# Kernel optimization log

Hardware: AMD Instinct MI355X
Metric: run time of the kernel (lower is better)

## Reference

```python
import math
import jax
import jax.numpy as jnp
from jax import lax

D_MODEL = 2048
BATCH = 2
SEQ = 4096
DEPTH = 4
DEC_BATCH = 32
DEC_SEQ = 4
PAST_LEN = 16384

N_BRANCH = 4
BRANCH_WIDTH = D_MODEL // 2
GLA_HEADS = 4
GLA_QK = BRANCH_WIDTH // 2
GLA_V = BRANCH_WIDTH
GLA_DK = GLA_QK // GLA_HEADS
GLA_DV = GLA_V // GLA_HEADS
GLA_GATE_RANK = 16
GLA_TAU = 16.0
GLA_CHUNK = 64
SWA_HEAD_DIM = 64
SWA_Q_HEADS = BRANCH_WIDTH // SWA_HEAD_DIM
SWA_KV_HEADS = 2
WINDOW = 128
SWA_BLOCK = 128
RWKV_HEAD = 64
RWKV_HEADS = BRANCH_WIDTH // RWKV_HEAD
RWKV_DECAY_RANK = 64
RWKV_A_RANK = 64
RWKV_GATE_RANK = 128
RWKV_SIZES = (BRANCH_WIDTH, BRANCH_WIDTH, BRANCH_WIDTH, RWKV_DECAY_RANK, RWKV_A_RANK, RWKV_GATE_RANK)
RWKV_COLS = 3 * BRANCH_WIDTH + RWKV_DECAY_RANK + RWKV_A_RANK + RWKV_GATE_RANK
MEM_TOKENS = 256
MEM_HEADS = 4
MEM_HEAD_DIM = BRANCH_WIDTH // MEM_HEADS
D_FF = -(-8 * D_MODEL // (3 * 256)) * 256
DEEPNORM_ALPHA = (2 * DEPTH) ** 0.25
DEEPNORM_BETA = (8 * DEPTH) ** -0.25
NEG = -1e30
IN_SIZES = (GLA_QK, GLA_QK, GLA_V, GLA_V, GLA_GATE_RANK,
            SWA_Q_HEADS * SWA_HEAD_DIM, SWA_KV_HEADS * SWA_HEAD_DIM, SWA_KV_HEADS * SWA_HEAD_DIM,
            RWKV_COLS, MEM_HEADS * MEM_HEAD_DIM, N_BRANCH * D_MODEL)


def _split(u, sizes):
    pts, acc = [], 0
    for s in sizes[:-1]:
        acc += s
        pts.append(acc)
    return jnp.split(u, pts, axis=-1)


def _heads(t, h):
    return t.reshape(t.shape[:-1] + (h, t.shape[-1] // h))


def layer_norm(x, g, b, eps=1e-5):
    xf = x.astype(jnp.float32)
    mu = xf.mean(-1, keepdims=True)
    var = jnp.mean(jnp.square(xf - mu), -1, keepdims=True)
    return ((xf - mu) * lax.rsqrt(var + eps) * g + b).astype(x.dtype)


def head_norm(o, g, b, eps):
    of = o.astype(jnp.float32)
    mu = of.mean(-1, keepdims=True)
    var = jnp.mean(jnp.square(of - mu), -1, keepdims=True)
    n = (of - mu) * lax.rsqrt(var + eps)
    return n.reshape(o.shape[:-2] + (-1,)) * g + b


def alibi_slopes():
    return 2.0 ** (-8.0 * jnp.arange(1, SWA_Q_HEADS + 1, dtype=jnp.float32) / SWA_Q_HEADS)


def sink_softmax(s, sink):
    m = jnp.maximum(s.max(-1, keepdims=True), sink)
    p = jnp.exp(s - m)
    return p / (p.sum(-1, keepdims=True) + jnp.exp(sink - m))


def gla_chunked(q, k, v, log_a, s0):
    B, L, H, _ = q.shape
    C = math.gcd(GLA_CHUNK, L)
    n = L // C

    def to_chunks(t):
        return t.reshape(B, n, C, H, t.shape[-1]).transpose(1, 0, 3, 2, 4)

    causal = jnp.tril(jnp.ones((C, C), dtype=bool))

    def step(S, inp):
        qi, ki, vi, ai = inp
        b = jnp.cumsum(ai, axis=-2)
        q_dec = qi * jnp.exp(b)
        att = jnp.einsum('bhtk,bhsk->bhts', q_dec, ki * jnp.exp(-b))
        att = jnp.where(causal, att, 0.0)
        o = jnp.einsum('bhts,bhsv->bhtv', att, vi) + jnp.einsum('bhtk,bhkv->bhtv', q_dec, S)
        b_last = b[:, :, -1:, :]
        S = (jnp.exp(b_last[:, :, 0, :])[..., None] * S
             + jnp.einsum('bhsk,bhsv->bhkv', ki * jnp.exp(b_last - b), vi))
        return S, o

    S, o = lax.scan(step, s0, (to_chunks(q), to_chunks(k), to_chunks(v), to_chunks(log_a)))
    return o.transpose(1, 0, 3, 2, 4).reshape(B, L, H, v.shape[-1]), S


def swa_banded(q, k, v, sinks):
    B, L, HQ, D = q.shape
    KV = k.shape[2]
    G = HQ // KV
    T = SWA_BLOCK
    nb = L // T
    qb = q.reshape(B, nb, T, KV, G, D)

    def with_prev(t):
        tb = t.reshape(B, nb, T, KV, D)
        prev = jnp.concatenate([jnp.zeros_like(tb[:, :1]), tb[:, :-1]], axis=1)
        return jnp.concatenate([prev, tb], axis=2)

    k2, v2 = with_prev(k), with_prev(v)
    s = jnp.einsum('bntkgd,bnskd->bnkgts', qb, k2).astype(jnp.float32) * SWA_HEAD_DIM ** -0.5
    dist = T + jnp.arange(T)[:, None] - jnp.arange(2 * T)[None, :]
    valid = (dist >= 0) & (dist <= WINDOW)
    valid = valid[None] & ((jnp.arange(nb) > 0)[:, None, None] | (jnp.arange(2 * T) >= T)[None, None, :])
    slopes = alibi_slopes().reshape(KV, G, 1, 1)
    s = jnp.where(valid[None, :, None, None], s - slopes * dist, NEG)
    p = sink_softmax(s, sinks.astype(jnp.float32).reshape(KV, G, 1, 1))
    o = jnp.einsum('bnkgts,bnskd->bntkgd', p.astype(v.dtype), v2)
    return o.reshape(B, L, HQ, D)


def swa_with_buffer(q, k, v, kbuf, vbuf, sinks):
    B, L, HQ, D = q.shape
    KV = k.shape[2]
    G = HQ // KV
    W = kbuf.shape[1]
    kc = jnp.concatenate([kbuf.astype(k.dtype), k], axis=1)
    vc = jnp.concatenate([vbuf.astype(v.dtype), v], axis=1)
    s = jnp.einsum('btkgd,bskd->bkgts', q.reshape(B, L, KV, G, D), kc).astype(jnp.float32) * SWA_HEAD_DIM ** -0.5
    dist = W + jnp.arange(L)[:, None] - jnp.arange(W + L)[None, :]
    valid = (dist >= 0) & (dist <= WINDOW)
    slopes = alibi_slopes().reshape(KV, G, 1, 1)
    s = jnp.where(valid, s - slopes * dist, NEG)
    p = sink_softmax(s, sinks.astype(jnp.float32).reshape(KV, G, 1, 1))
    o = jnp.einsum('bkgts,bskd->btkgd', p.astype(v.dtype), vc).reshape(B, L, HQ, D)
    return o, kc[:, L:], vc[:, L:]


def rwkv7_scan(r, w, k, v, kk, a, s0):
    def step(S, inp):
        rt, wt, kt, vt, kkt, at = inp
        S = (S * wt[:, :, None, :]
             - jnp.einsum('bhvk,bhk->bhv', S, kkt)[..., None] * (kkt * at)[:, :, None, :]
             + vt[..., None] * kt[:, :, None, :])
        return S, jnp.einsum('bhvk,bhk->bhv', S, rt)

    xs = tuple(t.transpose(1, 0, 2, 3) for t in (r, w, k, v, kk, a))
    S, y = lax.scan(step, s0, xs)
    return y.transpose(1, 0, 2, 3), S


def rwkv7_branch(ru, prev, s0, p):
    B, L, _ = ru.shape
    f32 = jnp.float32
    shifted = jnp.concatenate([prev.astype(ru.dtype), ru[:, :-1]], axis=1)
    xm = (ru + (shifted - ru) * p['rwkv_mu']).astype(f32)
    r, k, v, wd, ad, gd = _split(xm, RWKV_SIZES)
    log_w = -jax.nn.softplus(-(p['rwkv_w0'] + jnp.tanh(wd) @ p['rwkv_w2'])) - 0.5
    decay = jnp.exp(-jnp.exp(log_w))
    a = jax.nn.sigmoid(p['rwkv_a0'] + ad @ p['rwkv_a2'])
    g = jax.nn.sigmoid(gd) @ p['rwkv_g2']
    kk = _heads(k * p['rwkv_k_k'], RWKV_HEADS)
    kk = kk / jnp.maximum(jnp.sqrt(jnp.sum(kk * kk, axis=-1, keepdims=True)), 1e-12)
    k = k * (1.0 + (a - 1.0) * p['rwkv_k_a'])
    rh, kh, vh, ah, wh = (_heads(t, RWKV_HEADS) for t in (r, k, v, a, decay))
    y, S = rwkv7_scan(rh, wh, kh, vh, kk, ah, s0.astype(f32))
    y = head_norm(y, p['rwkv_ln_g'], p['rwkv_ln_b'], 64e-5)
    bonus = (jnp.sum(rh * kh * p['rwkv_r_k'], axis=-1, keepdims=True) * vh).reshape(B, L, BRANCH_WIDTH)
    out = (y + bonus) * g
    return out.astype(ru.dtype), S.astype(s0.dtype), ru[:, -1:]


def mem_attend(q, mk, mv):
    s = jnp.einsum('bthd,bmhd->bhtm', q, mk.astype(q.dtype)).astype(jnp.float32) * MEM_HEAD_DIM ** -0.5
    pr = jax.nn.softmax(s, axis=-1)
    return jnp.einsum('bhtm,bmhd->bthd', pr.astype(q.dtype), mv.astype(q.dtype))


def trunk_layer(h, p, mem_k, mem_v, gla_s0, rwkv_s0, rwkv_prev, swa_kbuf, swa_vbuf):
    B, L, _ = h.shape
    f32 = jnp.float32
    u = h @ p['w_in']
    gq, gk, gv, gr, ga, sq, sk, sv, ru, mq, gpre = _split(u, IN_SIZES)

    log_a = jax.nn.log_sigmoid((ga @ p['gla_a_up'] + p['gla_a_b']).astype(f32)) / GLA_TAU
    o_a, gla_s = gla_chunked(_heads(gq, GLA_HEADS).astype(f32) * GLA_DK ** -0.5,
                             _heads(gk, GLA_HEADS).astype(f32),
                             _heads(gv, GLA_HEADS).astype(f32),
                             _heads(log_a, GLA_HEADS), gla_s0.astype(f32))
    o_a = (head_norm(o_a, p['gla_norm_g'], p['gla_norm_b'], 1e-5) * jax.nn.silu(gr.astype(f32))).astype(h.dtype)

    q_b = _heads(sq, SWA_Q_HEADS)
    k_b = _heads(sk, SWA_KV_HEADS)
    v_b = _heads(sv, SWA_KV_HEADS)
    if swa_kbuf is None:
        o_b = swa_banded(q_b, k_b, v_b, p['swa_sinks'])
        new_kbuf, new_vbuf = k_b[:, L - WINDOW:], v_b[:, L - WINDOW:]
    else:
        o_b, new_kbuf, new_vbuf = swa_with_buffer(q_b, k_b, v_b, swa_kbuf, swa_vbuf, p['swa_sinks'])
    o_b = o_b.reshape(B, L, BRANCH_WIDTH).astype(h.dtype)

    o_c, rwkv_s, rwkv_last = rwkv7_branch(ru, rwkv_prev, rwkv_s0, p)

    o_m = mem_attend(_heads(mq, MEM_HEADS), mem_k, mem_v).reshape(B, L, BRANCH_WIDTH).astype(h.dtype)

    branches = jnp.stack([o_a, o_b, o_c.astype(h.dtype), o_m], axis=2)
    gate = jax.nn.sigmoid(gpre.reshape(B, L, N_BRANCH, D_MODEL) + p['gate_b'])
    merged = jnp.einsum('btnd,btnd->btd', gate, jnp.einsum('btnw,nwd->btnd', branches, p['w_branch']))
    x = layer_norm(DEEPNORM_ALPHA * h + merged @ p['w_out'], p['ln1_g'], p['ln1_b'])

    gg, uu = jnp.split(x @ p['w_gu'], 2, axis=-1)
    x = layer_norm(DEEPNORM_ALPHA * x + (jax.nn.silu(gg) * uu) @ p['w_down'], p['ln2_g'], p['ln2_b'])
    return x, new_kbuf, new_vbuf, gla_s, rwkv_s, rwkv_last


def setup_inputs(seed: int = 0) -> dict:
    key = jax.random.key(seed)
# ... rest of the reference not shown
```

## Files before the change

kernel.hip:

```cpp
#include <hip/hip_runtime.h>
#include <cstdio>
#include <cstdint>
#include <cstring>

#define LAS __attribute__((address_space(3)))
typedef unsigned short bf16_t;
typedef short bf16x8 __attribute__((ext_vector_type(8)));
typedef float f32x4 __attribute__((ext_vector_type(4)));
typedef float f32x2 __attribute__((ext_vector_type(2)));
typedef unsigned u32x4 __attribute__((ext_vector_type(4)));
typedef unsigned u32x2 __attribute__((ext_vector_type(2)));

constexpr int DM = 2048, NL = 4;
constexpr int PB = 2, PS = 4096, MP = PB * PS;
constexpr int SB = 32, SS = 4, MS = SB * SS;
constexpr int MT = MP + MS;
constexpr int MPAD = 8448;
constexpr int NIN = 16912, NINP = 17152;
constexpr int U_GQ = 0, U_GK = 512, U_GV = 1024, U_GR = 2048, U_GA = 3072, U_SQ = 3328, U_SK = 4352, U_SV = 4480, U_RU = 4608, U_MQ = 7936, U_GP = 8960;
constexpr int RWC = 3328, BW = 1024, DFF = 5632, MEMT = 256;
constexpr float ALPHA = 1.681792830507429f;

constexpr size_t O_YP = 0;
constexpr size_t O_YS = O_YP + (size_t)MP * DM;
// ... 1138 lines not shown
            for (int j = 0; j < 64; ++j) S[j] = p[j]; }
        else {
#pragma unroll
            for (int j = 0; j < 64; ++j) S[j] = 0.f; }
        const float lg = lng[h * 64 + lane], lb = lnb[h * 64 + lane];
        for (int t = 0; t < L; ++t) {
            const size_t base = (size_t)(row0 + t) * BW + h * 64; const float v = V[base + lane];
            float d = 0.f;
#pragma unroll
            for (int j = 0; j < 64; ++j) d += S[j] * KK[base + j];
            float y = 0.f;
#pragma unroll
            for (int j = 0; j < 64; ++j) { S[j] = S[j] * WD[base + j] - d * BV[base + j] + v * K2[base + j]; y += S[j] * R[base + j]; }
            const float mean = wave_sum(y) * (1.0f / 64.0f), dy = y - mean, var = wave_sum(dy * dy) * (1.0f / 64.0f);
            const float yn = dy * rsqrtf(var + 64e-5f) * lg + lb;
            OB[base + lane] = f2bf((yn + BON[base + lane]) * G[base + lane]);
        }
        float* op = (sq < PB ? outP + (((size_t)sq * 16 + h) * 64 + lane) * 64 : outS + (((size_t)(sq - PB) * 16 + h) * 64 + lane) * 64);
#pragma unroll
        for (int j = 0; j < 64; ++j) op[j] = S[j];
    }
}
__device__ __forceinline__ void ph_rwkv_scan2(const Ctx& c, int boff, const float* __restrict__ RW, const float* __restrict__ s0, const float* __restrict__ lng, const float* __restrict__ lnb, bf16_t* __restrict__ OB,
                                              float* __restrict__ outP, float* __restrict__ outS) {
    LAS float* opb = (LAS float*)c.lds;
    LAS float* yb = opb + 2 * 16 * 384;
    const int tid = c.tid, lane = c.lane, w = c.wave, rl = lane >> 3, cg = lane & 7, vrow = w * 8 + rl;
    const float* G = RW + 6 * (size_t)MPAD * BW; const float* BON = RW + 7 * (size_t)MPAD * BW;
    for (int u = (c.bid - boff + c.G) % c.G; u < (PB + SB) * 16; u += c.G) {
        const int sq = u >> 4, h = u & 15;
        int row0, L; seq_info(sq, row0, L);
        float S[8];
        if (sq >= PB) { const float* p = s0 + (((size_t)(sq - PB) * 16 + h) * 64 + vrow) * 64 + cg * 8;
#pragma unroll
            for (int j = 0; j < 8; ++j) S[j] = p[j]; }
        else {
#pragma unroll
            for (int j = 0; j < 8; ++j) S[j] = 0.f; }
        const float lg = lng[h * 64 + lane], lb = lnb[h * 64 + lane];
        const int nb = (L + 15) >> 4;
#define RW_STAGE(bi_) do { const int t0_ = (bi_) * 16, nT_ = (L - t0_) < 16 ? (L - t0_) : 16; LAS float* dst_ = opb + ((bi_) & 1) * 16 * 384; \
        for (int idx = tid; idx < nT_ * 96; idx += 512) { const int t = idx / 96, rem = idx - t * 96, slot = rem >> 4, c4 = rem & 15; \
            const int arr = slot == 0 ? 1 : slot == 1 ? 4 : slot == 2 ? 5 : slot == 3 ? 2 : slot == 4 ? 0 : 3; \
            *(LAS f32x4*)(dst_ + t * 384 + slot * 64 + c4 * 4) = *(const f32x4*)(RW + (size_t)arr * MPAD * BW + (size_t)(row0 + t0_ + t) * BW + h * 64 + c4 * 4); } } while (0)
        RW_STAGE(0);
        for (int bi = 0; bi < nb; ++bi) {
            __syncthreads();
            if (bi + 1 < nb) RW_STAGE(bi + 1);
            const int t0 = bi * 16, nT = (L - t0) < 16 ? (L - t0) : 16; const LAS float* src = opb + (bi & 1) * 16 * 384;
            for (int tt = 0; tt < nT; ++tt) {
                const LAS float* b = src + tt * 384 + cg * 8;
                const f32x4 w0 = *(const LAS f32x4*)(b), w1 = *(const LAS f32x4*)(b + 4), k0 = *(const LAS f32x4*)(b + 64), k1 = *(const LAS f32x4*)(b + 68);
                const f32x4 b0 = *(const LAS f32x4*)(b + 128), b1 = *(const LAS f32x4*)(b + 132), q0 = *(const LAS f32x4*)(b + 192), q1 = *(const LAS f32x4*)(b + 196);
                const f32x4 r0 = *(const LAS f32x4*)(b + 256), r1 = *(const LAS f32x4*)(b + 260); const float v = src[tt * 384 + 320 + vrow];
                float d = (S[0] * k0[0] + S[1] * k0[1]) + (S[2] * k0[2] + S[3] * k0[3]) + (S[4] * k1[0] + S[5] * k1[1]) + (S[6] * k1[2] + S[7] * k1[3]);
                d += __shfl_xor(d, 1, 64); d += __shfl_xor(d, 2, 64); d += __shfl_xor(d, 4, 64);
                float y = 0.f;
#pragma unroll
                for (int j = 0; j < 4; ++j) { S[j] = S[j] * w0[j] - d * b0[j] + v * q0[j]; y += S[j] * r0[j]; S[4 + j] = S[4 + j] * w1[j] - d * b1[j] + v * q1[j]; y += S[4 + j] * r1[j]; }
                y += __shfl_xor(y, 1, 64); y += __shfl_xor(y, 2, 64); y += __shfl_xor(y, 4, 64);
                if (cg == 0) yb[tt * 64 + vrow] = y;
            }
            __syncthreads();
            for (int tt = w; tt < nT; tt += 8) {
                const float y = yb[tt * 64 + lane]; const float mean = wave_sum(y) * (1.0f / 64.0f), dy = y - mean, var = wave_sum(dy * dy) * (1.0f / 64.0f);
                const float yn = dy * rsqrtf(var + 64e-5f) * lg + lb; const size_t o = (size_t)(row0 + t0 + tt) * BW + h * 64 + lane;
                OB[o] = f2bf((yn + BON[o]) * G[o]);
            }
        }
#undef RW_STAGE
        float* op = (sq < PB ? outP + (((size_t)sq * 16 + h) * 64 + vrow) * 64 : outS + (((size_t)(sq - PB) * 16 + h) * 64 + vrow) * 64) + cg * 8;
#pragma unroll
        for (int j = 0; j < 8; ++j) op[j] = S[j];
        __syncthreads();
    }
}
constexpr int RS_SLOTS = 8, RS_SLOT_B = RB_EL * 2;
__device__ __forceinline__ void ph_rwkv_seq(const Ctx& c, int boff, const bf16_t* __restrict__ RB, const float* __restrict__ s0, float* __restrict__ outP, float* __restrict__ outS, bf16_t* __restrict__ OB) {
    const int lane = c.lane, r = lane & 15, q = lane >> 4, w = c.wave;
    LAS unsigned char* ring = c.lds;
    const int side = c.bid < 32 ? c.bid : c.bid - 64, nside = c.G - 64;
    for (int u = (c.bid >= boff && c.bid < boff + 32) ? c.bid - boff : ((c.bid < 32 || c.bid >= 96) ? 32 + side : (PB + SB) * 16); u < (PB + SB) * 16; u = u < 32 ? (PB + SB) * 16 : u + nside) {
        const int sq = u >> 4, h = u & 15;
        int nch, ch0, row0, ntok; const float* sp = nullptr; float* op;
        if (sq < PB) { nch = 256; ch0 = (sq * 16 + h) * 256; row0 = sq * PS; ntok = 16; op = outP + (size_t)(sq * 16 + h) * 4096; }
        else { nch = 1; ch0 = PB * 16 * 256 + (sq - PB) * 16 + h; row0 = MP + (sq - PB) * SS; ntok = SS; sp = s0 + (size_t)((sq - PB) * 16 + h) * 4096; op = outS + (size_t)((sq - PB) * 16 + h) * 4096; }
        if (w >= 4) {
            const int lw = w - 4, p0 = lw < 2 ? lw * 5 : 10 + (lw - 2) * 4, np = lw < 2 ? 5 : 4;
#define RS_ISSUE(ci_) do { const int cc_ = (ci_) < nch ? (ci_) : nch - 1; const char* g_ = (const char*)(RB + (size_t)(ch0 + cc_) * RB_EL) + p0 * 1024 + lane * 16; \
            LAS unsigned char* d_ = ring + ((ci_) % RS_SLOTS) * RS_SLOT_B + p0 * 1024; \
            _Pragma("unroll") for (int p_ = 0; p_ < 5; ++p_) if (p_ < np) __builtin_amdgcn_global_load_lds((const unsigned*)(g_ + p_ * 1024), (LAS unsigned*)(d_ + p_ * 1024), 16, 0, 0); } while (0)
            for (int ci = 0; ci < RS_SLOTS - 1; ++ci) RS_ISSUE(ci);
            if (lw < 2) asm volatile("s_waitcnt vmcnt(30)" ::: "memory"); else asm volatile("s_waitcnt vmcnt(24)" ::: "memory");
            __builtin_amdgcn_s_barrier();
            for (int ci = 0; ci < nch; ++ci) {
                RS_ISSUE(ci + RS_SLOTS - 1);
                if (lw < 2) asm volatile("s_waitcnt vmcnt(30)" ::: "memory"); else asm volatile("s_waitcnt vmcnt(24)" ::: "memory");
                __builtin_amdgcn_s_barrier();
            }
#undef RS_ISSUE
            asm volatile("s_waitcnt vmcnt(0)" ::: "memory");
        } else {
            const int vb = w; f32x4 acc[4];
#pragma unroll
            for (int kb = 0; kb < 4; ++kb) acc[kb] = sp ? *(const f32x4*)(sp + (size_t)(vb * 16 + r) * 64 + kb * 16 + q * 4) : (f32x4){0.f, 0.f, 0.f, 0.f};
            const bf16x8 zfrag = (bf16x8){0, 0, 0, 0, 0, 0, 0, 0};
            __builtin_amdgcn_s_barrier();
            for (int ci = 0; ci < nch; ++ci) {
                const LAS bf16_t* blob = (const LAS bf16_t*)(ring + (ci % RS_SLOTS) * RS_SLOT_B);
                bf16x8 mf[4][2], khf[4], qpf[2];
#pragma unroll
                for (int kb = 0; kb < 4; ++kb) { mf[kb][0] = *(const LAS bf16x8*)(blob + (kb * 16 + r) * 72 + q * 8); mf[kb][1] = *(const LAS bf16x8*)(blob + (kb * 16 + r) * 72 + 32 + q * 8);
                    khf[kb] = q < 2 ? *(const LAS bf16x8*)(blob + RB_KHP + (kb * 16 + r) * 24 + q * 8) : zfrag; }
                qpf[0] = *(const LAS bf16x8*)(blob + RB_QP + r * 72 + q * 8); qpf[1] = *(const LAS bf16x8*)(blob + RB_QP + r * 72 + 32 + q * 8);
                const bf16x8 vt = q < 2 ? *(const LAS bf16x8*)(blob + RB_VT + (vb * 16 + r) * 24 + q * 8) : zfrag;
                const bf16x8 ep = q < 2 ? *(const LAS bf16x8*)(blob + RB_EP + r * 24 + q * 8) : zfrag;
                const bf16x8 t0 = pack_acc(acc[0], acc[1]), t1 = pack_acc(acc[2], acc[3]);
                __builtin_amdgcn_sched_barrier(0);
#pragma unroll
                for (int kb = 0; kb < 4; ++kb) acc[kb] = mma16(mf[kb][0], t0, (f32x4){0.f, 0.f, 0.f, 0.f});
#pragma unroll
                for (int kb = 0; kb < 4; ++kb) acc[kb] = mma16(mf[kb][1], t1, acc[kb]);
#pragma unroll
                for (int kb = 0; kb < 4; ++kb) acc[kb] = mma16(khf[kb], vt, acc[kb]);
                f32x4 y = mma16(t0, qpf[0], (f32x4){0.f, 0.f, 0.f, 0.f}); y = mma16(t1, qpf[1], y); y = mma16(vt, ep, y);
                if (r < ntok) { u32x2 o; o.x = pk2(y[0], y[1]); o.y = pk2(y[2], y[3]); *(u32x2*)(OB + (size_t)(row0 + ci * 16 + r) * BW + h * 64 + vb * 16 + q * 4) = o; }
                asm volatile("s_waitcnt lgkmcnt(0)" ::: "memory");
                __builtin_amdgcn_s_barrier();
            }
#pragma unroll
            for (int kb = 0; kb < 4; ++kb) *(f32x4*)(op + (size_t)(vb * 16 + r) * 64 + kb * 16 + q * 4) = acc[kb];
        }
        __syncthreads();
    }
}
__device__ __forceinline__ void ph_rwkv_fin(const Ctx& c, const float* __restrict__ RW, const float* __restrict__ lng, const float* __restrict__ lnb, const bf16_t* __restrict__ RAW, bf16_t* __restrict__ OB) {
    const int lane = c.lane; const float* G = RW + 6 * (size_t)MPAD * BW; const float* BON = RW + 7 * (size_t)MPAD * BW;
    for (int i = c.bid * 8 + c.wave; i < MT * 4; i += c.G * 8) {
        const int row = i >> 2, cc = (i & 3) * 256 + lane * 4; const size_t o = (size_t)row * BW + cc; bf16_t* p = OB + o;
        const u32x2 raw = *(const u32x2*)(RAW + o); float x[4] = {__uint_as_float(raw.x << 16), __uint_as_float(raw.x & 0xffff0000u), __uint_as_float(raw.y << 16), __uint_as_float(raw.y & 0xffff0000u)};
        float s = (x[0] + x[1]) + (x[2] + x[3]); s += __shfl_xor(s, 1, 64); s += __shfl_xor(s, 2, 64); s += __shfl_xor(s, 4, 64); s += __shfl_xor(s, 8, 64);
        const float mean = s * (1.0f / 64.0f); float qq = 0.f;
#pragma unroll
        for (int j = 0; j < 4; ++j) { const float d = x[j] - mean; qq += d * d; }
        qq += __shfl_xor(qq, 1, 64); qq += __shfl_xor(qq, 2, 64); qq += __shfl_xor(qq, 4, 64); qq += __shfl_xor(qq, 8, 64);
        const float rstd = rsqrtf(qq * (1.0f / 64.0f) + 64e-5f);
        const f32x4 gg = *(const f32x4*)(lng + cc), bb = *(const f32x4*)(lnb + cc), bo = *(const f32x4*)(BON + o), gt = *(const f32x4*)(G + o); float ov[4];
#pragma unroll
        for (int j = 0; j < 4; ++j) ov[j] = ((x[j] - mean) * rstd * gg[j] + bb[j] + bo[j]) * gt[j];
        u32x2 oo; oo.x = pk2(ov[0], ov[1]); oo.y = pk2(ov[2], ov[3]); *(u32x2*)p = oo;
    }
}

__device__ __forceinline__ void ph_memattn_sample(const Ctx& c, const bf16_t* __restrict__ U, const float* __restrict__ mk, const float* __restrict__ mv, bf16_t* __restrict__ OB) {
    LAS float* qs = (LAS float*)c.lds; LAS float* ps = qs + 2 * 4 * 256;
    const int hh = c.tid >> 8, vt = c.tid & 255, lane = c.lane;
    for (int u = c.bid; u < SB * 2; u += c.G) {
        const int sq = u >> 1, h = (u & 1) * 2 + hh;
#pragma unroll
        for (int t = 0; t < 4; ++t) qs[(hh * 4 + t) * 256 + vt] = bf2f(U[(size_t)(MP + sq * SS + t) * NINP + U_MQ + h * 256 + vt]) * 0.0625f;
        __syncthreads();
        { const float* kr = mk + (((size_t)sq * MEMT + vt) * 4 + h) * 256; float s[4] = {0.f, 0.f, 0.f, 0.f};
            for (int d = 0; d < 256; d += 4) { const f32x4 kv = *(const f32x4*)(kr + d);
#pragma unroll
                for (int t = 0; t < 4; ++t) { const LAS float* qq = qs + (hh * 4 + t) * 256 + d; s[t] += kv[0] * qq[0] + kv[1] * qq[1] + kv[2] * qq[2] + kv[3] * qq[3]; } }
#pragma unroll
            for (int t = 0; t < 4; ++t) ps[(hh * 4 + t) * 256 + vt] = s[t]; }
        __syncthreads();
        { LAS float* pr = ps + c.wave * 256; float x[4]; float mx = -3.0e38f;
#pragma unroll
            for (int j = 0; j < 4; ++j) { x[j] = pr[lane + 64 * j]; mx = fmaxf(mx, x[j]); }
            mx = wave_max(mx); float s = 0.f;
#pragma unroll
            for (int j = 0; j < 4; ++j) { x[j] = __expf(x[j] - mx); s += x[j]; }
            const float inv = 1.0f / wave_sum(s);
#pragma unroll
            for (int j = 0; j < 4; ++j) pr[lane + 64 * j] = x[j] * inv; }
        __syncthreads();
        { float o[4] = {0.f, 0.f, 0.f, 0.f}; const float* vr = mv + ((size_t)sq * MEMT * 4 + h) * 256 + vt;
            for (int m = 0; m < MEMT; ++m) { const float vv = vr[(size_t)m * 1024];
#pragma unroll
                for (int t = 0; t < 4; ++t) o[t] += ps[(hh * 4 + t) * 256 + m] * vv; }
#pragma unroll
            for (int t = 0; t < 4; ++t) OB[(size_t)(MP + sq * SS + t) * BW + h * 256 + vt] = f2bf(o[t]); }
        __syncthreads();
    }
}

template <int K, int LDA, int LDB> __device__ __forceinline__ void skinny_pair(const Ctx& c, const bf16_t* __restrict__ A, const bf16_t* __restrict__ B0, const bf16_t* __restrict__ B1, f32x4 (&out)[2], int rot) {
    LAS f32x4* red = (LAS f32x4*)c.lds;
    const int lane = c.lane, r = lane & 15, q = lane >> 4, w = c.wave;
    constexpr int KS = K / 8;
    const bf16_t* ap = A + (size_t)r * LDA + w * KS + q * 8; const bf16_t* b0 = B0 + (size_t)r * LDB + w * KS + q * 8; const bf16_t* b1 = B1 + (size_t)r * LDB + w * KS + q * 8;
    f32x4 acc[2][8];
#pragma unroll
    for (int n = 0; n < 2; ++n)
#pragma unroll
        for (int m = 0; m < 8; ++m) acc[n][m] = (f32x4){0.f, 0.f, 0.f, 0.f};
    int kk = (int)((unsigned)rot % (unsigned)(KS / 32));
#pragma unroll 2
    for (int it = 0; it < KS / 32; ++it) { const int ks = kk; kk = kk + 1 == KS / 32 ? 0 : kk + 1;
        const bf16x8 f0 = *(const bf16x8*)(b0 + ks * 32), f1 = *(const bf16x8*)(b1 + ks * 32); bf16x8 af[8];
#pragma unroll
        for (int m = 0; m < 8; ++m) af[m] = *(const bf16x8*)(ap + (size_t)(m * 16) * LDA + ks * 32);
        __builtin_amdgcn_sched_barrier(0);
#pragma unroll
        for (int m = 0; m < 8; ++m) { acc[0][m] = mma16(f0, af[m], acc[0][m]); acc[1][m] = mma16(f1, af[m], acc[1][m]); } }
    __syncthreads();
#pragma unroll
    for (int n = 0; n < 2; ++n)
#pragma unroll
        for (int m = 0; m < 8; ++m) red[(w * 16 + n * 8 + m) * 64 + lane] = acc[n][m];
    __syncthreads();
#pragma unroll
    for (int n = 0; n < 2; ++n) { f32x4 s = red[(n * 8 + w) * 64 + lane];
#pragma unroll
        for (int ww = 1; ww < 8; ++ww) s += red[(ww * 16 + n * 8 + w) * 64 + lane];
        out[n] = s; }
}
template <int K, int LDA, int LDB> __device__ __forceinline__ f32x4 skinny_one(const Ctx& c, const bf16_t* __restrict__ A, const bf16_t* __restrict__ B0, int rot) {
    LAS f32x4* red = (LAS f32x4*)c.lds;
    const int lane = c.lane, r = lane & 15, q = lane >> 4, w = c.wave;
    constexpr int KS = K / 8, NK = KS / 32;
    const bf16_t* ap = A + (size_t)r * LDA + w * KS + q * 8; const bf16_t* b0 = B0 + (size_t)r * LDB + w * KS + q * 8;
    f32x4 acc[8];
#pragma unroll
    for (int m = 0; m < 8; ++m) acc[m] = (f32x4){0.f, 0.f, 0.f, 0.f};
    int kk = (int)((unsigned)rot % (unsigned)NK);
#pragma unroll 4
    for (int it = 0; it < NK; ++it) { const int ks = kk; kk = kk + 1 == NK ? 0 : kk + 1;
        const bf16x8 f0 = *(const bf16x8*)(b0 + ks * 32); bf16x8 af[8];
#pragma unroll
        for (int m = 0; m < 8; ++m) af[m] = *(const bf16x8*)(ap + (size_t)(m * 16) * LDA + ks * 32);
        __builtin_amdgcn_sched_barrier(0);
#pragma unroll
        for (int m = 0; m < 8; ++m) acc[m] = mma16(f0, af[m], acc[m]); }
    __syncthreads();
#pragma unroll
    for (int m = 0; m < 8; ++m) red[(w * 8 + m) * 64 + lane] = acc[m];
    __syncthreads();
    f32x4 s = red[w * 64 + lane];
#pragma unroll
    for (int ww = 1; ww < 8; ++ww) s += red[(ww * 8 + w) * 64 + lane];
    return s;
}
__device__ __forceinline__ u32x2 pk4(const f32x4 v) { u32x2 o; o.x = pk2(v[0], v[1]); o.y = pk2(v[2], v[3]); return o; }
#define SKINNY_LOOP(total_) for (int s = c.bid - base; s >= 0 && s < (total_); s += ncu)
__device__ __forceinline__ void ph_sk_in(const Ctx& c, int base, int ncu, const bf16_t* __restrict__ HB, const bf16_t* __restrict__ W, bf16_t* __restrict__ U) {
    const int r = c.lane & 15, q = c.lane >> 4, w = c.wave;
    SKINNY_LOOP(NINP / 32) { f32x4 o[2]; skinny_pair<DM, DM, DM>(c, HB + (size_t)MP * DM, W + (size_t)(s * 32) * DM, W + (size_t)(s * 32 + 16) * DM, o, s);
        bf16_t* up = U + (size_t)(MP + w * 16 + r) * NINP + s * 32 + q * 4; *(u32x2*)up = pk4(o[0]); *(u32x2*)(up + 16) = pk4(o[1]); }
}
__device__ __forceinline__ void ph_sk_merge(const Ctx& c, int base, int ncu, const bf16_t* __restrict__ BR, const bf16_t* __restrict__ W, const bf16_t* __restrict__ U, const float* __restrict__ gate_b, bf16_t* __restrict__ MGB) {
    const int r = c.lane & 15, q = c.lane >> 4, w = c.wave;
    SKINNY_LOOP(DM / 16) { const size_t row = (size_t)(MP + w * 16 + r); const int col = s * 16 + q * 4; f32x4 tot = (f32x4){0.f, 0.f, 0.f, 0.f};
#pragma unroll 1
        for (int z = 0; z < 4; ++z) { const f32x4 o = skinny_one<BW, BW, BW>(c, BR + ((size_t)z * MPAD + MP) * BW, W + ((size_t)z * DM + s * 16) * BW, s + z);
            const u32x2 gp = *(const u32x2*)(U + row * NINP + U_GP + z * DM + col); const f32x4 gb = *(const f32x4*)(gate_b + z * DM + col);
            tot[0] += sigmoidf_(__uint_as_float(gp.x << 16) + gb[0]) * o[0]; tot[1] += sigmoidf_(__uint_as_float(gp.x & 0xffff0000u) + gb[1]) * o[1];
            tot[2] += sigmoidf_(__uint_as_float(gp.y << 16) + gb[2]) * o[2]; tot[3] += sigmoidf_(__uint_as_float(gp.y & 0xffff0000u) + gb[3]) * o[3]; }
        *(u32x2*)(MGB + row * DM + col) = pk4(tot); }
}
template <int K> __device__ __forceinline__ void ph_sk_res(const Ctx& c, int base, int ncu, const bf16_t* __restrict__ A, const bf16_t* __restrict__ W, const float* __restrict__ R, float* __restrict__ Y) {
    const int r = c.lane & 15, q = c.lane >> 4, w = c.wave;
    SKINNY_LOOP(DM / 16) { const f32x4 o = skinny_one<K, K, K>(c, A + (size_t)MP * K, W + (size_t)(s * 16) * K, s);
        const size_t off = (size_t)(MP + w * 16 + r) * DM + s * 16 + q * 4; *(f32x4*)(Y + off) = *(const f32x4*)(R + off) * ALPHA + o; }
}
__device__ __forceinline__ void ph_sk_gu(const Ctx& c, int base, int ncu, const bf16_t* __restrict__ X1B, const bf16_t* __restrict__ W, bf16_t* __restrict__ ACT) {
    const int r = c.lane & 15, q = c.lane >> 4, w = c.wave;
    SKINNY_LOOP(DFF / 16) { const int t = s >> 3, j0 = (s & 7) * 16; f32x4 o[2];
        skinny_pair<DM, DM, DM>(c, X1B + (size_t)MP * DM, W + (size_t)(t * 256 + j0) * DM, W + (size_t)(t * 256 + 128 + j0) * DM, o, s);
        f32x4 v;
#pragma unroll
        for (int j = 0; j < 4; ++j) v[j] = o[0][j] * sigmoidf_(o[0][j]) * o[1][j];
        *(u32x2*)(ACT + (size_t)(MP + w * 16 + r) * DFF + t * 128 + j0 + q * 4) = pk4(v); }
}
#undef SKINNY_LOOP

constexpr int LDS_BAR_OFF = 147456;
constexpr int LDS_BYTES = LDS_BAR_OFF + 64;
struct Args { const float* in[37]; float* out; unsigned char* ws; };

typedef pg8::Gemm<DM, DM, DM, 2, 8, NL, 1, false, 0, 0, (long)DM * DM, 0> GemmMem;
typedef pg8::Gemm<DM, DM, DM, MP / 256, NINP / 256> GemmIn;
typedef pg8::Gemm<NINP, 1024, 256, PS / 256, 1, 8, 4, false, (long)PS * NINP, 256, 256 * 1024, 256> GemmScore;
typedef pg8::Gemm<256, 256, 256, PS / 256, 1, 8, 4, false, (long)4 * 4096 * 256, (long)4096 * 256, 4 * 65536, 65536> GemmPV;
typedef pg8::Gemm<BW, BW, BW, MP / 256, DM / 256, 4, 1, true, (long)MPAD * BW, 0, (long)DM * BW, 0> GemmBranch;
typedef pg8::Gemm<DM, DM, DM, MP / 256, DM / 256> GemmOut;
typedef pg8::Gemm<DM, DM, DM, MP / 256, 2 * DFF / 256> GemmGU;
typedef pg8::Gemm<DFF, DFF, DFF, MP / 256, DM / 256> GemmDown;
template <class GT> __device__ __forceinline__ GT mk_gemm(const Ctx& c, const bf16_t* A, const bf16_t* B) { GT g; g.A = A; g.B = B; g.G = c.G; g.c = c.bid; return g; }

template <int OFF> __device__ __forceinline__ unsigned long long karg_u64(unsigned long long kargs) {
    unsigned long long p; asm volatile("s_load_dwordx2 %0, %1, %2\n\ts_waitcnt lgkmcnt(0)" : "=s"(p) : "s"(kargs), "n"(OFF) : "memory"); return p;
}
#define GPTR(T, x) ((T*)(__attribute__((address_space(1))) T*)(x))
#define INP(k) GPTR(const float, karg_u64<(k) * 8>(kargs))
#define OUTP() GPTR(float, karg_u64<37 * 8>(kargs))
#define WSP() GPTR(unsigned char, karg_u64<38 * 8>(kargs))

__global__ void __launch_bounds__(512, 2) mega_fwd(Args a_unused) {
    extern __shared__ __attribute__((aligned(16))) unsigned char lds_raw[];
    const unsigned long long kargs = (unsigned long long)__builtin_amdgcn_kernarg_segment_ptr();
    Ctx c0; c0.tid = threadIdx.x; c0.lane = c0.tid & 63; c0.wave = __builtin_amdgcn_readfirstlane(c0.tid >> 6); c0.bid = blockIdx.x; c0.G = gridDim.x; c0.lds = (LAS unsigned char*)lds_raw;
    if (c0.tid < 4) ((LAS unsigned*)(c0.lds + LDS_BAR_OFF))[c0.tid] = 0u;
    __syncthreads();
    const XcdBarrier bar = xcd_barrier_post((unsigned*)(WSP() + WS_CTL), (volatile LAS unsigned*)(c0.lds + LDS_BAR_OFF));

#define WPREP_LAYER(cc_, L_) do { unsigned char* ws_ = WSP(); \
      ph_wprep(cc_, INP(10) + (size_t)(L_) * DM * NIN, (bf16_t*)(ws_ + WS_WIN) + (size_t)(L_) * NINP * DM, DM, NIN, NINP, 1, 1, 0, 0); \
      ph_wprep(cc_, INP(29) + (size_t)(L_) * 4 * BW * DM, (bf16_t*)(ws_ + WS_WBR) + (size_t)(L_) * 4 * DM * BW, BW, DM, DM, 0, 4, (size_t)BW * DM, (size_t)DM * BW); \
      ph_wprep(cc_, INP(30) + (size_t)(L_) * DM * DM, (bf16_t*)(ws_ + WS_WOUT) + (size_t)(L_) * DM * DM, DM, DM, DM, 0, 1, 0, 0); \
      ph_wprep(cc_, INP(33) + (size_t)(L_) * DM * 2 * DFF, (bf16_t*)(ws_ + WS_WGU) + (size_t)(L_) * 2 * DFF * DM, DM, 2 * DFF, 2 * DFF, 2, 1, 0, 0); \
      ph_wprep(cc_, INP(34) + (size_t)(L_) * DFF * DM, (bf16_t*)(ws_ + WS_WDN) + (size_t)(L_) * DM * DFF, DFF, DM, DM, 0, 1, 0, 0); } while (0)
    { const Ctx c = fresh(c0); unsigned char* ws = WSP();
      ph_wprep(c, INP(28), (bf16_t*)(ws + WS_WMEM), DM, DM, DM, 0, NL, (size_t)DM * DM, (size_t)DM * DM);
      WPREP_LAYER(c, 0);
      ph_lrw(c, INP(19), INP(21), INP(22), (bf16_t*)(ws + WS_LRW));
      ph_xprep(c, INP(0), INP(1), INP(2), (float*)(ws + WS_HF), (bf16_t*)(ws + WS_HB), (bf16_t*)(ws + WS_MEMB)); }
    xcd_barrier(bar);
    { const Ctx c = fresh(c0); unsigned char* ws = WSP(); float* out = OUTP();
      GemmMem g = mk_gemm<GemmMem>(c, (const bf16_t*)(ws + WS_MEMB), (const bf16_t*)(ws + WS_WMEM));
      pg8::EpiMem E; E.outK = out + O_MKP; E.outV = out + O_MVP; E.kb = (bf16_t*)(ws + WS_MKB); E.vt = (bf16_t*)(ws + WS_MVT); pg8::gemm_phase<GemmMem, pg8::EpiMem, true, true>(c.lds, c.tid, g, E); }

    for (int l = 0; l < NL; ++l) {
        { const Ctx c = fresh(c0); unsigned char* ws = WSP();
          GemmIn g = mk_gemm<GemmIn>(c, (const bf16_t*)(ws + WS_HB), (const bf16_t*)(ws + WS_WIN) + (size_t)l * NINP * DM);
          pg8::EpiBf16 E; E.O = (bf16_t*)(ws + WS_U); E.zs = 0; E.ldc = NINP; E.pad = 0; pg8::gemm_phase<GemmIn, pg8::EpiBf16, true, true>(c.lds, c.tid, g, E); }
        { const Ctx c = fresh(c0); unsigned char* ws = WSP(); ph_sk_in(c, c.G > 192 ? 96 : 0, c.G > 192 ? c.G - 96 : c.G, (const bf16_t*)(ws + WS_HB), (const bf16_t*)(ws + WS_WIN) + (size_t)l * NINP * DM, (bf16_t*)(ws + WS_U)); }
        xcd_barrier(bar);
        { const Ctx c = fresh(c0); unsigned char* ws = WSP(); float* out = OUTP(); const bf16_t* U = (const bf16_t*)(ws + WS_U); bf16_t* BR = (bf16_t*)(ws + WS_BR);
          (void)out; (void)BR;
          ph_gla_pre(c, U, INP(12) + (size_t)l * 16 * 512, INP(13) + (size_t)l * 512, (bf16_t*)(ws + WS_GLQD), (bf16_t*)(ws + WS_GLKH), (bf16_t*)(ws + WS_GLE), (bf16_t*)(ws + WS_GLVT), (float*)(ws + WS_GLGC)); }
        { const Ctx c = fresh(c0); unsigned char* ws = WSP();
          ph_rwkv_pre(c, (const bf16_t*)(ws + WS_U), INP(9) + (size_t)l * SB * RWC, INP(17) + (size_t)l * RWC, INP(18) + (size_t)l * BW, INP(19) + (size_t)l * 64 * BW, INP(20) + (size_t)l * BW, INP(21) + (size_t)l * 64 * BW,
                       INP(22) + (size_t)l * 128 * BW, INP(23) + (size_t)l * BW, INP(24) + (size_t)l * BW, INP(25) + (size_t)l * BW, (float*)(ws + WS_RW), (bf16_t*)(ws + WS_RB), (const bf16_t*)(ws + WS_LRW) + (size_t)l * 1024 * 256); }
        { const Ctx c = fresh(c0); unsigned char* ws = WSP();
          GemmScore g = mk_gemm<GemmScore>(c, (const bf16_t*)(ws + WS_U) + U_MQ, (const bf16_t*)(ws + WS_MKB) + (size_t)l * 512 * 1024); g.c = (c.bid + c.G / 2) % c.G;
          pg8::EpiScore E; E.SC = (float*)(ws + WS_SC); pg8::gemm_phase<GemmScore, pg8::EpiScore, true, true>(c.lds, c.tid, g, E); }
        xcd_barrier(bar);
        { const Ctx c = fresh(c0); unsigned char* ws = WSP(); float* out = OUTP();
          ph_rwkv_seq(c, 64, (const bf16_t*)(ws + WS_RB), INP(8) + (size_t)l * SB * 16 * 4096, out + O_RWP + (size_t)l * PB * 16 * 4096, out + O_RWS + (size_t)l * SB * 16 * 4096,
                      (bf16_t*)(ws + WS_RAW) + (size_t)MPAD * BW); }
        { const Ctx c = fresh(c0); unsigned char* ws = WSP(); float* out = OUTP();
          ph_gla_seq(c, 32, (const bf16_t*)(ws + WS_GLQD), (const bf16_t*)(ws + WS_GLKH), (const bf16_t*)(ws + WS_GLE), (const bf16_t*)(ws + WS_GLVT), (const float*)(ws + WS_GLGC),
                     INP(7) + (size_t)l * SB * 4 * 32768, out + O_GLAP + (size_t)l * PB * 4 * 32768, out + O_GLAS + (size_t)l * SB * 4 * 32768, (bf16_t*)(ws + WS_RAW)); }
        if ((c0.bid < 32 || c0.bid >= 96) && c0.G > 96) {
        { Ctx c = fresh(c0); c.bid = c.bid < 32 ? c.bid : c.bid - 64; c.G = c.G - 64; unsigned char* ws = WSP(); ph_softmax256(c, (const float*)(ws + WS_SC), (bf16_t*)(ws + WS_PB), 8 * 4096); }
        { Ctx c = fresh(c0); c.bid = c.bid < 32 ? c.bid : c.bid - 64; c.G = c.G - 64; unsigned char* ws = WSP(); ph_swa_prompt(c, (const bf16_t*)(ws + WS_U), INP(16) + (size_t)l * 16, (bf16_t*)(ws + WS_BR) + (size_t)MPAD * BW); }
        { Ctx c = fresh(c0); c.bid = c.bid < 32 ? c.bid : c.bid - 64; c.G = c.G - 64; unsigned char* ws = WSP();
          ph_swa_sample(c, (const bf16_t*)(ws + WS_U), INP(3) + (size_t)l * SB * 16384, INP(4) + (size_t)l * SB * 16384, INP(16) + (size_t)l * 16, (bf16_t*)(ws + WS_BR) + (size_t)MPAD * BW); }
        { Ctx c = fresh(c0); c.bid = c.bid < 32 ? c.bid : c.bid - 64; c.G = c.G - 64; unsigned char* ws = WSP();
          ph_memattn_sample(c, (const bf16_t*)(ws + WS_U), INP(5) + (size_t)l * SB * MEMT * 1024, INP(6) + (size_t)l * SB * MEMT * 1024, (bf16_t*)(ws + WS_BR) + (size_t)3 * MPAD * BW); }
        { Ctx c = fresh(c0); c.bid = c.bid < 32 ? c.bid : c.bid - 64; c.G = c.G - 64; unsigned char* ws = WSP();
          ph_copy_outs(c, (const bf16_t*)(ws + WS_U), INP(3) + (size_t)l * SB * 16384, INP(4) + (size_t)l * SB * 16384, OUTP(), l); }
          if (l + 1 < NL) { Ctx c = fresh(c0); c.bid = c.bid < 32 ? c.bid : c.bid - 64; c.G = c.G - 64; WPREP_LAYER(c, l + 1); }
        }
        xcd_barrier(bar);
        { const Ctx c = fresh(c0); unsigned char* ws = WSP(); ph_rwkv_fin(c, (const float*)(ws + WS_RW), INP(26) + (size_t)l * BW, INP(27) + (size_t)l * BW, (const bf16_t*)(ws + WS_RAW) + (size_t)MPAD * BW, (bf16_t*)(ws + WS_BR) + (size_t)2 * MPAD * BW); }
        { const Ctx c = fresh(c0); unsigned char* ws = WSP(); ph_gla_fin(c, (const bf16_t*)(ws + WS_U), INP(14) + (size_t)l * BW, INP(15) + (size_t)l * BW, (const bf16_t*)(ws + WS_RAW), (bf16_t*)(ws + WS_BR)); }
        { const Ctx c = fresh(c0); unsigned char* ws = WSP();
          GemmPV g = mk_gemm<GemmPV>(c, (const bf16_t*)(ws + WS_PB), (const bf16_t*)(ws + WS_MVT) + (size_t)l * 8 * 65536);
          pg8::EpiPV E; E.O = (bf16_t*)(ws + WS_BR) + (size_t)3 * MPAD * BW; pg8::gemm_phase<GemmPV, pg8::EpiPV, true, true>(c.lds, c.tid, g, E); }
        xcd_barrier(bar);
        { const Ctx c = fresh(c0); unsigned char* ws = WSP();
          GemmBranch g = mk_gemm<GemmBranch>(c, (const bf16_t*)(ws + WS_BR), (const bf16_t*)(ws + WS_WBR) + (size_t)l * 4 * DM * BW);
          pg8::EpiMerge E; E.MG = (float*)(ws + WS_MG); E.MGB = (bf16_t*)(ws + WS_MGB); E.U = (const bf16_t*)(ws + WS_U); E.gate_b = INP(11) + (size_t)l * 4 * DM; pg8::gemm_phase<GemmBranch, pg8::EpiMerge, true, true>(c.lds, c.tid, g, E); }
        { const Ctx c = fresh(c0); unsigned char* ws = WSP(); ph_sk_merge(c, 0, c.G, (const bf16_t*)(ws + WS_BR), (const bf16_t*)(ws + WS_WBR) + (size_t)l * 4 * DM * BW, (const bf16_t*)(ws + WS_U), INP(11) + (size_t)l * 4 * DM, (bf16_t*)(ws + WS_MGB)); }
        xcd_barrier(bar);
        { const Ctx c = fresh(c0); unsigned char* ws = WSP();
          GemmOut g = mk_gemm<GemmOut>(c, (const bf16_t*)(ws + WS_MGB), (const bf16_t*)(ws + WS_WOUT) + (size_t)l * DM * DM);
          pg8::EpiRes E; E.R = (const float*)(ws + WS_HF); E.Y = (float*)(ws + WS_Y); pg8::gemm_phase<GemmOut, pg8::EpiRes, true, true>(c.lds, c.tid, g, E); }
        { const Ctx c = fresh(c0); unsigned char* ws = WSP(); ph_sk_res<DM>(c, c.G > 192 ? 128 : 0, c.G > 192 ? c.G - 128 : c.G, (const bf16_t*)(ws + WS_MGB), (const bf16_t*)(ws + WS_WOUT) + (size_t)l * DM * DM, (const float*)(ws + WS_HF), (float*)(ws + WS_Y)); }
        xcd_barrier(bar);
        { const Ctx c = fresh(c0); unsigned char* ws = WSP(); ph_ln(c, (const float*)(ws + WS_Y), INP(31) + (size_t)l * DM, INP(32) + (size_t)l * DM, (float*)(ws + WS_X1F), (bf16_t*)(ws + WS_X1B), nullptr, MT, 0); }
        xcd_barrier(bar);
        { const Ctx c = fresh(c0); unsigned char* ws = WSP();
          GemmGU g = mk_gemm<GemmGU>(c, (const bf16_t*)(ws + WS_X1B), (const bf16_t*)(ws + WS_WGU) + (size_t)l * 2 * DFF * DM);
          pg8::EpiSwiGLU E; E.O = (bf16_t*)(ws + WS_ACT); pg8::gemm_phase<GemmGU, pg8::EpiSwiGLU, true, true>(c.lds, c.tid, g, E); }
        { const Ctx c = fresh(c0); unsigned char* ws = WSP(); ph_sk_gu(c, c.G > 192 ? 128 : 0, c.G > 192 ? c.G - 128 : c.G, (const bf16_t*)(ws + WS_X1B), (const bf16_t*)(ws + WS_WGU) + (size_t)l * 2 * DFF * DM, (bf16_t*)(ws + WS_ACT)); }
        xcd_barrier(bar);
        { const Ctx c = fresh(c0); unsigned char* ws = WSP();
          GemmDown g = mk_gemm<GemmDown>(c, (const bf16_t*)(ws + WS_ACT), (const bf16_t*)(ws + WS_WDN) + (size_t)l * DM * DFF);
          pg8::EpiRes E; E.R = (const float*)(ws + WS_X1F); E.Y = (float*)(ws + WS_Y); pg8::gemm_phase<GemmDown, pg8::EpiRes, true, true>(c.lds, c.tid, g, E); }
        { const Ctx c = fresh(c0); unsigned char* ws = WSP(); ph_sk_res<DFF>(c, 0, c.G, (const bf16_t*)(ws + WS_ACT), (const bf16_t*)(ws + WS_WDN) + (size_t)l * DM * DFF, (const float*)(ws + WS_X1F), (float*)(ws + WS_Y)); }
        xcd_barrier(bar);
        { const Ctx c = fresh(c0); unsigned char* ws = WSP(); float* out = OUTP(); ph_ln(c, (const float*)(ws + WS_Y), INP(35) + (size_t)l * DM, INP(36) + (size_t)l * DM, (float*)(ws + WS_HF), (bf16_t*)(ws + WS_HB), l == NL - 1 ? out : nullptr, MT, MT); }
        xcd_barrier(bar);
    }
}

extern "C" void kernel_launch(void* const* d_in, const int* in_sizes, int n_in, void* d_out, int out_size, void* d_ws, size_t ws_size, hipStream_t stream) {
    static int grid = 0;
    if (grid == 0) {
        if (n_in != 37 || (size_t)out_size != O_END || ws_size < WS_END) { fprintf(stderr, "kernel_launch: unexpected sizes (n_in %d out %d ws %zu need %zu)\n", n_in, out_size, ws_size, (size_t)WS_END); grid = -1; return; }
        int dev = 0, cus = 0;
        if (hipGetDevice(&dev) != hipSuccess || hipDeviceGetAttribute(&cus, hipDeviceAttributeMultiprocessorCount, dev) != hipSuccess) { grid = -1; return; }
        if (hipFuncSetAttribute((const void*)mega_fwd, hipFuncAttributeMaxDynamicSharedMemorySize, LDS_BYTES) != hipSuccess) { fprintf(stderr, "kernel_launch: hipFuncSetAttribute failed\n"); grid = -1; return; }
        int per_cu = 0;
        if (hipOccupancyMaxActiveBlocksPerMultiprocessor(&per_cu, (const void*)mega_fwd, 512, LDS_BYTES) != hipSuccess || per_cu < 1) { fprintf(stderr, "kernel_launch: occupancy query says %d\n", per_cu); }
        (void)hipGetLastError();
        grid = cus;
    }
    if (grid < 0) return;
    (void)hipMemsetAsync((unsigned char*)d_ws + WS_CTL, 0, XCD_BAR_WORDS * sizeof(unsigned), stream);
    Args a; memset(&a, 0, sizeof a);
    for (int i = 0; i < 37; ++i) a.in[i] = (const float*)d_in[i];
    a.out = (float*)d_out; a.ws = (unsigned char*)d_ws;
    hipLaunchKernelGGL(mega_fwd, dim3(grid), dim3(512), LDS_BYTES, stream, a);
}
```

Measured before the change: 8.674 ms.

## Use MFMA for sample memory-attention scores and spread next-layer weight prep across blocks

Replaces the scalar fp32 QK dot products in the sample cross-attention with bf16 MFMA tiles. Keys are packed from fp32 to bf16 on the fly and the query staging in LDS is dropped. Next-layer weight preparation was done only by the side blocks; it is now split into finer virtual blocks, with the 64 otherwise idle GLA/RWKV blocks taking a share. The PV loop is also unrolled and work rotation is offset. Rounding the keys to bf16 adds a small precision loss in the scores.

```diff
diff --git a/kernel.hip b/kernel.hip
--- a/kernel.hip
+++ b/kernel.hip
@@ -1314,20 +1314,26 @@
     }
 }
 
-__device__ __forceinline__ void ph_memattn_sample(const Ctx& c, const bf16_t* __restrict__ U, const float* __restrict__ mk, const float* __restrict__ mv, bf16_t* __restrict__ OB) {
-    LAS float* qs = (LAS float*)c.lds; LAS float* ps = qs + 2 * 4 * 256;
-    const int hh = c.tid >> 8, vt = c.tid & 255, lane = c.lane;
-    for (int u = c.bid; u < SB * 2; u += c.G) {
+__device__ __forceinline__ void ph_memattn_sample(const Ctx& c, int boff, const bf16_t* __restrict__ U, const float* __restrict__ mk, const float* __restrict__ mv, bf16_t* __restrict__ OB) {
+    LAS float* ps = (LAS float*)c.lds;
+    const int hh = c.tid >> 8, vt = c.tid & 255, lane = c.lane, r = lane & 15, q = lane >> 4, w4 = c.wave & 3;
+    for (int u = (c.bid - boff + c.G) % c.G; u < SB * 2; u += c.G) {
         const int sq = u >> 1, h = (u & 1) * 2 + hh;
-#pragma unroll
-        for (int t = 0; t < 4; ++t) qs[(hh * 4 + t) * 256 + vt] = bf2f(U[(size_t)(MP + sq * SS + t) * NINP + U_MQ + h * 256 + vt]) * 0.0625f;
-        __syncthreads();
-        { const float* kr = mk + (((size_t)sq * MEMT + vt) * 4 + h) * 256; float s[4] = {0.f, 0.f, 0.f, 0.f};
-            for (int d = 0; d < 256; d += 4) { const f32x4 kv = *(const f32x4*)(kr + d);
-#pragma unroll
-                for (int t = 0; t < 4; ++t) { const LAS float* qq = qs + (hh * 4 + t) * 256 + d; s[t] += kv[0] * qq[0] + kv[1] * qq[1] + kv[2] * qq[2] + kv[3] * qq[3]; } }
-#pragma unroll
-            for (int t = 0; t < 4; ++t) ps[(hh * 4 + t) * 256 + vt] = s[t]; }
+        bf16x8 qf[8];
+#pragma unroll
+        for (int ks = 0; ks < 8; ++ks) { u32x4 raw = (u32x4){0u, 0u, 0u, 0u};
+            if (r < 4) raw = *(const u32x4*)(U + (size_t)(MP + sq * SS + r) * NINP + U_MQ + h * 256 + ks * 32 + q * 8);
+            qf[ks] = __builtin_bit_cast(bf16x8, raw); }
+#pragma unroll 1
+        for (int mt = 0; mt < 4; ++mt) { const float* kr = mk + (((size_t)sq * MEMT + (w4 * 4 + mt) * 16 + r) * 4 + h) * 256 + q * 8; f32x4 ka[8], kb2[8];
+#pragma unroll
+            for (int ks = 0; ks < 8; ++ks) { ka[ks] = *(const f32x4*)(kr + ks * 32); kb2[ks] = *(const f32x4*)(kr + ks * 32 + 4); }
+            __builtin_amdgcn_sched_barrier(0);
+            f32x4 d = (f32x4){0.f, 0.f, 0.f, 0.f};
+#pragma unroll
+            for (int ks = 0; ks < 8; ++ks) { u32x4 p; p.x = pk2(ka[ks][0], ka[ks][1]); p.y = pk2(ka[ks][2], ka[ks][3]); p.z = pk2(kb2[ks][0], kb2[ks][1]); p.w = pk2(kb2[ks][2], kb2[ks][3]);
+                d = mma16(__builtin_bit_cast(bf16x8, p), qf[ks], d); }
+            if (r < 4) *(LAS f32x4*)(ps + (hh * 4 + r) * 256 + (w4 * 4 + mt) * 16 + q * 4) = d * 0.0625f; }
         __syncthreads();
         { LAS float* pr = ps + c.wave * 256; float x[4]; float mx = -3.0e38f;
 #pragma unroll
@@ -1340,6 +1346,7 @@
             for (int j = 0; j < 4; ++j) pr[lane + 64 * j] = x[j] * inv; }
         __syncthreads();
         { float o[4] = {0.f, 0.f, 0.f, 0.f}; const float* vr = mv + ((size_t)sq * MEMT * 4 + h) * 256 + vt;
+#pragma unroll 8
             for (int m = 0; m < MEMT; ++m) { const float vv = vr[(size_t)m * 1024];
 #pragma unroll
                 for (int t = 0; t < 4; ++t) o[t] += ps[(hh * 4 + t) * 256 + m] * vv; }
@@ -1513,10 +1520,14 @@
         { Ctx c = fresh(c0); c.bid = c.bid < 32 ? c.bid : c.bid - 64; c.G = c.G - 64; unsigned char* ws = WSP();
           ph_swa_sample(c, (const bf16_t*)(ws + WS_U), INP(3) + (size_t)l * SB * 16384, INP(4) + (size_t)l * SB * 16384, INP(16) + (size_t)l * 16, (bf16_t*)(ws + WS_BR) + (size_t)MPAD * BW); }
         { Ctx c = fresh(c0); c.bid = c.bid < 32 ? c.bid : c.bid - 64; c.G = c.G - 64; unsigned char* ws = WSP();
-          ph_memattn_sample(c, (const bf16_t*)(ws + WS_U), INP(5) + (size_t)l * SB * MEMT * 1024, INP(6) + (size_t)l * SB * MEMT * 1024, (bf16_t*)(ws + WS_BR) + (size_t)3 * MPAD * BW); }
+          ph_memattn_sample(c, 64, (const bf16_t*)(ws + WS_U), INP(5) + (size_t)l * SB * MEMT * 1024, INP(6) + (size_t)l * SB * MEMT * 1024, (bf16_t*)(ws + WS_BR) + (size_t)3 * MPAD * BW); }
         { Ctx c = fresh(c0); c.bid = c.bid < 32 ? c.bid : c.bid - 64; c.G = c.G - 64; unsigned char* ws = WSP();
           ph_copy_outs(c, (const bf16_t*)(ws + WS_U), INP(3) + (size_t)l * SB * 16384, INP(4) + (size_t)l * SB * 16384, OUTP(), l); }
-          if (l + 1 < NL) { Ctx c = fresh(c0); c.bid = c.bid < 32 ? c.bid : c.bid - 64; c.G = c.G - 64; WPREP_LAYER(c, l + 1); }
+          if (l + 1 < NL) { Ctx c = fresh(c0); const int sd = c.bid < 32 ? c.bid : c.bid - 64; c.G = 2 * (c.G - 64) + 96;
+            c.bid = 2 * sd; WPREP_LAYER(c, l + 1); c.bid = 2 * sd + 1; WPREP_LAYER(c, l + 1); }
+        } else if (l + 1 < NL && c0.G > 96) { Ctx c = fresh(c0); const int nside2 = 2 * (c.G - 64); c.G = nside2 + 96;
+          if (c0.bid < 64) { c.bid = nside2 + 2 * (c0.bid - 32); WPREP_LAYER(c, l + 1); c.bid = nside2 + 2 * (c0.bid - 32) + 1; WPREP_LAYER(c, l + 1); }
+          else { c.bid = nside2 + 64 + (c0.bid - 64); WPREP_LAYER(c, l + 1); }
         }
         xcd_barrier(bar);
         { const Ctx c = fresh(c0); unsigned char* ws = WSP(); ph_rwkv_fin(c, (const float*)(ws + WS_RW), INP(26) + (size_t)l * BW, INP(27) + (size_t)l * BW, (const bf16_t*)(ws + WS_RAW) + (size_t)MPAD * BW, (bf16_t*)(ws + WS_BR) + (size_t)2 * MPAD * BW); }
```

New measurement: 8.601 ms. About the same (-0.8%).
